# Kernel tuning notes

Hardware: AMD Instinct MI355X
Metric: run time of the kernel (lower is better)

The kernel has to match this reference:

```python
import math
import jax, jax.numpy as jnp
from jax import lax

D_MODEL = 1024
BATCH = 16
SEQ = 2048
DEPTH = 2
DEC_BATCH = 16
DEC_SEQ = 16
PAST_LEN = 1024

CHUNK = 64
Q_BLOCK = 128
N_EVEN = (DEPTH + 1) // 2
N_ODD = DEPTH // 2
EPS = 1e-6
NEG = -1e30
D_FF = 2816
A_HEADS = 8
A_HEAD_DIM = 64
A_PAST_CHUNKS = 8
A_BAND = (A_PAST_CHUNKS + 1) * CHUNK
A_REL_CLIP = 64
B_HEADS = 4
B_HEAD_DIM = 64
T5_BUCKETS = 32
T5_MAX_DIST = 128
C_HEADS = 16
C_NOPE = 64
C_ROPE = 32
C_V = 64
C_Q_LORA = 384
C_KV_LORA = 256
ROPE_THETA = 10000.0

A_W = A_HEADS * A_HEAD_DIM
B_W = B_HEADS * 2 * B_HEAD_DIM
E_IN_W = 3 * A_W + 3 * B_W
E_OUT_W = A_W + B_W
C_IN_W = C_Q_LORA + C_KV_LORA + C_ROPE


F32 = jnp.float32


def rmsnorm(x, g):
    x32 = x.astype(F32)
    y = x32 * lax.rsqrt(jnp.mean(x32 * x32, axis=-1, keepdims=True) + EPS)
    return (y * g.astype(F32)).astype(x.dtype)


def swiglu_ffn(x, g, w_gu, w_down):
    h = rmsnorm(x, g) @ w_gu
    gate, up = jnp.split(h, 2, axis=-1)
    return (jax.nn.silu(gate) * up) @ w_down


def masked_softmax(logits, mask):
    return jax.nn.softmax(jnp.where(mask, logits, NEG), axis=-1)


def chunk_causal_mask(q_pos, k_pos):
    return (k_pos[None, :] // CHUNK) <= (q_pos[:, None] // CHUNK)


def t5_bucket(rel):
    nb = T5_BUCKETS // 2
    max_exact = nb // 2
    ret = jnp.where(rel > 0, nb, 0)
    n = jnp.abs(rel)
    n_f = jnp.maximum(n, 1).astype(F32)
    large = max_exact + (jnp.log(n_f / max_exact) / math.log(T5_MAX_DIST / max_exact)
                         * (nb - max_exact)).astype(jnp.int32)
    large = jnp.minimum(large, nb - 1)
    return ret + jnp.where(n < max_exact, n, large)


def rope(x, pos):
    half = x.shape[-1] // 2
    inv = ROPE_THETA ** (-jnp.arange(half, dtype=F32) / half)
    ang = pos.astype(F32)[:, None] * inv[None, :]
    cos = jnp.cos(ang)[None, :, None, :]
    sin = jnp.sin(ang)[None, :, None, :]
    x32 = x.astype(F32)
    x1, x2 = x32[..., :half], x32[..., half:]
    return jnp.concatenate([x1 * cos - x2 * sin, x1 * sin + x2 * cos], axis=-1).astype(x.dtype)


def sweep_queries(fn, n_q, *q_arrays):
    def blk(i):
        start = i * Q_BLOCK
        qs = [lax.dynamic_slice_in_dim(a, start, Q_BLOCK, axis=1) for a in q_arrays]
        return fn(start + jnp.arange(Q_BLOCK), *qs)
    out = lax.map(blk, jnp.arange(n_q // Q_BLOCK))
    out = jnp.moveaxis(out, 0, 1)
    return out.reshape((out.shape[0], n_q) + out.shape[3:])


def a_attend(q, k, v, q_pos, k_pos, rel_table):
    logits = jnp.einsum('bqhd,bkhd->bhqk', q, k, preferred_element_type=F32) * (A_HEAD_DIM ** -0.5)
    rel = jnp.clip(q_pos[:, None] - k_pos[None, :], -A_REL_CLIP, A_REL_CLIP) + A_REL_CLIP
    logits = logits + rel_table[:, rel].astype(F32)
    qc, kc = q_pos[:, None] // CHUNK, k_pos[None, :] // CHUNK
    mask = (k_pos[None, :] >= 0) & (kc <= qc) & (kc >= qc - A_PAST_CHUNKS)
    p = masked_softmax(logits, mask)
    return jnp.einsum('bhqk,bkhd->bqhd', p.astype(v.dtype), v)


def a_prompt(q, k, v, rel_table):
    b, s = q.shape[:2]
    pad = A_PAST_CHUNKS * CHUNK
    kp = jnp.pad(k, ((0, 0), (pad, 0), (0, 0), (0, 0)))
    vp = jnp.pad(v, ((0, 0), (pad, 0), (0, 0), (0, 0)))

    def one_chunk(c):
        start = c * CHUNK
        qc = lax.dynamic_slice_in_dim(q, start, CHUNK, axis=1)
        kb = lax.dynamic_slice_in_dim(kp, start, A_BAND, axis=1)
        vb = lax.dynamic_slice_in_dim(vp, start, A_BAND, axis=1)
        q_pos = start + jnp.arange(CHUNK)
        k_pos = start - pad + jnp.arange(A_BAND)
        return a_attend(qc, kb, vb, q_pos, k_pos, rel_table)

    out = lax.map(one_chunk, jnp.arange(s // CHUNK))
    return jnp.moveaxis(out, 0, 1).reshape(b, s, A_HEADS, A_HEAD_DIM)


def a_sample(q, k, v, cache_k, cache_v, q_pos, rel_table):
    n_c = cache_k.shape[1]
    k_all = jnp.concatenate([cache_k, k], axis=1)
    v_all = jnp.concatenate([cache_v, v], axis=1)
    k_pos = jnp.concatenate([PAST_LEN - n_c + jnp.arange(n_c), q_pos])
    return a_attend(q, k_all, v_all, q_pos, k_pos, rel_table)


def diff_lambda(lq1, lk1, lq2, lk2, lam_init):
    return (jnp.exp(jnp.sum(lq1.astype(F32) * lk1.astype(F32)))
            - jnp.exp(jnp.sum(lq2.astype(F32) * lk2.astype(F32))) + lam_init)


def b_attend(q, k, v, q_pos, k_pos, t5_table, lam):
    q2 = q.reshape(q.shape[:3] + (2, B_HEAD_DIM))
    k2 = k.reshape(k.shape[:3] + (2, B_HEAD_DIM))
    logits = jnp.einsum('bqhmd,bkhmd->bhmqk', q2, k2, preferred_element_type=F32) * (B_HEAD_DIM ** -0.5)
    bias = t5_table[t5_bucket(k_pos[None, :] - q_pos[:, None])]
    logits = logits + jnp.transpose(bias, (2, 0, 1))[:, None].astype(F32)
    p = masked_softmax(logits, chunk_causal_mask(q_pos, k_pos))
    w = p[:, :, 0] - lam * p[:, :, 1]
    return jnp.einsum('bhqk,bkhe->bqhe', w.astype(v.dtype), v)


def even_project(h, w_in):
    b, s, _ = h.shape
    cuts = [A_W, 2 * A_W, 3 * A_W, 3 * A_W + B_W, 3 * A_W + 2 * B_W]
    aq, ak, av, bq, bk, bv = jnp.split(h @ w_in, cuts, axis=-1)
    ra = lambda t: t.reshape(b, s, A_HEADS, A_HEAD_DIM)
    rb = lambda t: t.reshape(b, s, B_HEADS, 2 * B_HEAD_DIM)
    return ra(aq), ra(ak), ra(av), rb(bq), rb(bk), rb(bv)


def even_merge(a_out, b_out, lam_init, subln_g, w_out):
    b, s = a_out.shape[:2]
    b_n = rmsnorm(b_out, subln_g) * (1.0 - lam_init)
    o = jnp.concatenate([a_out.reshape(b, s, A_W), b_n.reshape(b, s, B_W)], axis=-1)
    return o @ w_out


def c_project(h, pos, w_in, g_q, g_kv, w_q_up):
    b, s, _ = h.shape
    cq, ckv, kr = jnp.split(h @ w_in, [C_Q_LORA, C_Q_LORA + C_KV_LORA], axis=-1)
    q = (rmsnorm(cq, g_q) @ w_q_up).reshape(b, s, C_HEADS, C_NOPE + C_ROPE)
    q_nope = q[..., :C_NOPE]
    q_rope = rope(q[..., C_NOPE:], pos)
    ckv = rmsnorm(ckv, g_kv)
    kr = rope(kr[:, :, None, :], pos)[:, :, 0, :]
    return q_nope, q_rope, ckv, kr


def c_expand(c_kv, w_kv_up):
    b, k, _ = c_kv.shape
    kv = (c_kv @ w_kv_up).reshape(b, k, C_HEADS, C_NOPE + C_V)
    return kv[..., :C_NOPE], kv[..., C_NOPE:]


def c_attend(q_nope, q_rope, k_nope, v, k_rope, q_pos, k_pos):
    scale = (C_NOPE + C_ROPE) ** -0.5
    logits = (jnp.einsum('bqhd,bkhd->bhqk', q_nope, k_nope, preferred_element_type=F32)
              + jnp.einsum('bqhr,bkr->bhqk', q_rope, k_rope, preferred_element_type=F32)) * scale
    p = masked_softmax(logits, chunk_causal_mask(q_pos, k_pos))
    return jnp.einsum('bhqk,bkhd->bqhd', p.astype(v.dtype), v)


def setup_inputs(seed: int = 0) -> dict:
    key = jax.random.key(seed)
    ks = iter(jax.random.split(key, 40))
    nrm = lambda shape, scale: jax.random.normal(next(ks), shape, F32) * scale
    gain = lambda shape: 1.0 + 0.01 * jax.random.normal(next(ks), shape, F32)
    a_cache = min(A_PAST_CHUNKS * CHUNK, PAST_LEN)
    return {
        'x_prompt': nrm((BATCH, SEQ, D_MODEL), 1.0),
        'x_sample': nrm((DEC_BATCH, DEC_SEQ, D_MODEL), 1.0),
        'cache_a_k': nrm((N_EVEN, DEC_BATCH, a_cache, A_HEADS, A_HEAD_DIM), 1.0),
        'cache_a_v': nrm((N_EVEN, DEC_BATCH, a_cache, A_HEADS, A_HEAD_DIM), 1.0),
        'cache_b_k': nrm((N_EVEN, DEC_BATCH, PAST_LEN, B_HEADS, 2 * B_HEAD_DIM), 1.0),
        'cache_b_v': nrm((N_EVEN, DEC_BATCH, PAST_LEN, B_HEADS, 2 * B_HEAD_DIM), 1.0),
        'cache_c_kv': nrm((N_ODD, DEC_BATCH, PAST_LEN, C_KV_LORA), 1.0),
        'cache_c_kr': nrm((N_ODD, DEC_BATCH, PAST_LEN, C_ROPE), 1.0),
        't5_bias': nrm((T5_BUCKETS, B_HEADS), 0.2),
        'ffn1_norm': gain((DEPTH, D_MODEL)),
        'ffn1_w_gu': nrm((DEPTH, D_MODEL, 2 * D_FF), D_MODEL ** -0.5),
        'ffn1_w_down': nrm((DEPTH, D_FF, D_MODEL), D_FF ** -0.5),
        'mix_norm': gain((DEPTH, D_MODEL)),
        'ffn2_norm': gain((DEPTH, D_MODEL)),
        'ffn2_w_gu': nrm((DEPTH, D_MODEL, 2 * D_FF), D_MODEL ** -0.5),
        'ffn2_w_down': nrm((DEPTH, D_FF, D_MODEL), D_FF ** -0.5),
        'e_w_in': nrm((N_EVEN, D_MODEL, E_IN_W), D_MODEL ** -0.5),
        'a_rel_bias': nrm((N_EVEN, A_HEADS, 2 * A_REL_CLIP + 1), 0.2),
        'b_lambda_q1': nrm((N_EVEN, B_HEAD_DIM), 0.1),
        'b_lambda_k1': nrm((N_EVEN, B_HEAD_DIM), 0.1),
        'b_lambda_q2': nrm((N_EVEN, B_HEAD_DIM), 0.1),
        'b_lambda_k2': nrm((N_EVEN, B_HEAD_DIM), 0.1),
        'b_subln': gain((N_EVEN, 2 * B_HEAD_DIM)),
        'e_w_out': nrm((N_EVEN, E_OUT_W, D_MODEL), E_OUT_W ** -0.5),
        'c_w_in': nrm((N_ODD, D_MODEL, C_IN_W), D_MODEL ** -0.5),
        'c_q_norm': gain((N_ODD, C_Q_LORA)),
        'c_kv_norm': gain((N_ODD, C_KV_LORA)),
        'c_w_q_up': nrm((N_ODD, C_Q_LORA, C_HEADS * (C_NOPE + C_ROPE)), C_Q_LORA ** -0.5),
        'c_w_kv_up': nrm((N_ODD, C_KV_LORA, C_HEADS * (C_NOPE + C_V)), C_KV_LORA ** -0.5),
        'c_w_out': nrm((N_ODD, C_HEADS * C_V, D_MODEL), (C_HEADS * C_V) ** -0.5),
        'final_norm': gain((D_MODEL,)),
    }


def reference(x_prompt, x_sample, cache_a_k, cache_a_v, cache_b_k, cache_b_v, cache_c_kv, cache_c_kr,
              t5_bias, ffn1_norm, ffn1_w_gu, ffn1_w_down, mix_norm, ffn2_norm, ffn2_w_gu, ffn2_w_down,
              e_w_in, a_rel_bias, b_lambda_q1, b_lambda_k1, b_lambda_q2, b_lambda_k2, b_subln, e_w_out,
              c_w_in, c_q_norm, c_kv_norm, c_w_q_up, c_w_kv_up, c_w_out, final_norm):
    yp, ys = x_prompt, x_sample
    seq, t_new = x_prompt.shape[1], x_sample.shape[1]
    pos_p = jnp.arange(seq)
    pos_s = PAST_LEN + jnp.arange(t_new)
    pos_all_s = jnp.arange(PAST_LEN + t_new)
    a_keep = min(A_PAST_CHUNKS * CHUNK, seq)
    pak, pav, pbk, pbv, pckv, pckr = [], [], [], [], [], []
    sak, sav, sbk, sbv, sckv, sckr = [], [], [], [], [], []

    for layer in range(DEPTH):
        yp = yp + 0.5 * swiglu_ffn(yp, ffn1_norm[layer], ffn1_w_gu[layer], ffn1_w_down[layer])
        ys = ys + 0.5 * swiglu_ffn(ys, ffn1_norm[layer], ffn1_w_gu[layer], ffn1_w_down[layer])
        hp = rmsnorm(yp, mix_norm[layer])
        hs = rmsnorm(ys, mix_norm[layer])
# ... rest of the reference not shown
```

## Files before the change

### kernel.hip

```cpp
#include <hip/hip_runtime.h>
#include <cstdio>
#include <cstdint>
namespace pg8 {
#define PG8_LAS __attribute__((address_space(3)))
typedef unsigned short bf16_t;
typedef short bf16x8 __attribute__((ext_vector_type(8)));
typedef float f32x4 __attribute__((ext_vector_type(4)));
typedef unsigned u32x4 __attribute__((ext_vector_type(4)));
constexpr int BM = 256, BK = 64, HALF = 128, HTB = HALF * BK * 2  , STAGE_BYTES = 8 * HTB, NXCD = 8, WGM = 8;

__host__ __device__ __forceinline__ int lds_byte(int r, int c) { const int st = (r >> 4) * 2 + (c >> 5), rr = r & 15, cc = c & 31, ob = rr * 64 + cc * 2; return st * 1024 + (ob ^ (((ob >> 9) & 1) << 5)); }
__host__ __device__ __forceinline__ void stage_rc(int b, int& R, int& C) { const int st = b / 1024, sb = b % 1024, swz = sb ^ (((sb >> 9) & 1) << 5); R = (st >> 1) * 16 + swz / 64; C = (st & 1) * 32 + (swz % 64) / 2; }
__host__ __device__ __forceinline__ int perm32(int rho) { const int n = rho >> 4, i = rho & 15; return 8 * (i >> 2) + 4 * n + (i & 3); }

struct Unit { int pm, pn; };
struct Gemm { const bf16_t* A; const bf16_t* Bt; int M, N, K; };

struct StaticOrder {
    int nM, nN, nwg, G, c;
    __host__ __device__ void init(int M, int N, int G_, int c_) { nM = M / BM; nN = N / BM; nwg = nM * nN; G = G_; c = c_; }
    __host__ __device__ bool next(int i, Unit& u) const {
        const long L = (long)i * G + c; if (L >= nwg) return false;
        int wgid = (int)L; { const int q = nwg / NXCD, r = nwg % NXCD, xcd = wgid % NXCD, off = wgid / NXCD; wgid = (xcd < r ? xcd * (q + 1) : r * (q + 1) + (xcd - r) * q) + off; }
        const int nig = WGM * nN, gid = wgid / nig, fm = gid * WGM, gsz = (nM - fm) < WGM ? (nM - fm) : WGM;
// ... 475 lines not shown
        const float rs = rs_sample(ssps, srow); f32x4 o;
#pragma unroll
        for (int j = 0; j < 4; ++j) { const float g = acc[0][j] * rs, up = acc[1][j] * rs; o[j] = g * __builtin_amdgcn_rcpf(1.0f + __expf(-g)) * up; }
        u32x2 w; w.x = cvt_pk_bf16(o[0], o[1]); w.y = cvt_pk_bf16(o[2], o[3]);
        *(u32x2*)(act + (size_t)(TP + srow) * FF + cg * 16 + 4 * kq) = w;
    }
};
struct SkSwiglu4 { static __device__ __forceinline__ int brow(int cgp, int g) { const int cg = 2 * cgp + (g >> 1); return 256 * (cg >> 3) + 16 * (cg & 7) + 128 * (g & 1); }
    bf16_t* act; const float* ssps;
    __device__ __forceinline__ void operator()(const f32x4 (&acc)[4], int srow, int cgp, int kq) const {
        const float rs = rs_sample(ssps, srow);
#pragma unroll
        for (int q = 0; q < 2; ++q) { f32x4 o;
#pragma unroll
            for (int j = 0; j < 4; ++j) { const float g = acc[2 * q][j] * rs, up = acc[2 * q + 1][j] * rs; o[j] = g * __builtin_amdgcn_rcpf(1.0f + __expf(-g)) * up; }
            u32x2 w; w.x = cvt_pk_bf16(o[0], o[1]); w.y = cvt_pk_bf16(o[2], o[3]);
            *(u32x2*)(act + (size_t)(TP + srow) * FF + (2 * cgp + q) * 16 + 4 * kq) = w; }
    }
};
struct SkResid { static __device__ __forceinline__ int brow(int cg, int) { return 16 * cg; }
    float* x; bf16_t* xb; float* ssps; float alpha;
    __device__ __forceinline__ void operator()(const f32x4 (&acc)[1], int srow, int cg, int kq) const {
        bf16_t* xp = xb + (size_t)(TP + srow) * D + cg * 16 + 4 * kq;
        const u32x2 w0 = *(const u32x2*)xp; f32x4 a;
        a[0] = __uint_as_float(w0.x << 16); a[1] = __uint_as_float(w0.x & 0xffff0000u); a[2] = __uint_as_float(w0.y << 16); a[3] = __uint_as_float(w0.y & 0xffff0000u);
        a += acc[0] * alpha;
        u32x2 w; w.x = cvt_pk_bf16(a[0], a[1]); w.y = cvt_pk_bf16(a[2], a[3]);
        *(u32x2*)xp = w;
        float ss = (a[0] * a[0] + a[1] * a[1]) + (a[2] * a[2] + a[3] * a[3]);
        ss += __shfl_xor(ss, 16); ss += __shfl_xor(ss, 32);
        if (kq == 0) ssps[(size_t)srow * 64 + cg] = ss;
    }
};
struct SkIn0 { static __device__ __forceinline__ int brow(int cg, int) { return 16 * cg; }
    const float* ssps; unsigned char* ws; float* out;
    __device__ __forceinline__ void operator()(const f32x4 (&acc)[1], int srow, int cg, int kq) const {
        const int sec = cg >> 5, cs = (cg & 31) * 16 + 4 * kq, b_ = srow >> 4, t = srow & 15;
        const float sc = rs_sample(ssps, srow) * ((sec == 0 || sec == 3) ? QS_AB : 1.0f);
        const f32x4 a = acc[0] * sc;
        u32x2 w; w.x = cvt_pk_bf16(a[0], a[1]); w.y = cvt_pk_bf16(a[2], a[3]);
        *(u32x2*)((bf16_t*)(ws + WS_QA + (size_t)sec * QKV_SZ) + (size_t)(TP + srow) * 512 + cs) = w;
        if (sec == 0 || sec == 3) return;
        const size_t so = (sec == 1) ? O_SAK : (sec == 2) ? O_SAV : (sec == 4) ? O_SBK : O_SBV;
        *(f32x4*)(out + so + (size_t)srow * 512 + cs) = a;
        bf16_t* cat = (sec == 1) ? (bf16_t*)(ws + WS_KAS) + ((size_t)b_ * KA_ROWS + 512 + t) * 512
                    : (sec == 2) ? (bf16_t*)(ws + WS_VAS) + ((size_t)b_ * KA_ROWS + 512 + t) * 512
                    : (sec == 4) ? (bf16_t*)(ws + WS_KBS) + ((size_t)b_ * KB_ROWS + 1024 + t) * 512
                                 : (bf16_t*)(ws + WS_VBS) + ((size_t)b_ * KB_ROWS + 1024 + t) * 512;
        *(u32x2*)(cat + cs) = w;
    }
};
struct SkIn1 { static __device__ __forceinline__ int brow(int cg, int) { return 16 * cg; }
    const float* ssps; unsigned char* ws; float* out;
    __device__ __forceinline__ void operator()(const f32x4 (&acc)[1], int srow, int cg, int kq) const {
        const f32x4 a = acc[0] * rs_sample(ssps, srow);
        float ss = (a[0] * a[0] + a[1] * a[1]) + (a[2] * a[2] + a[3] * a[3]);
        ss += __shfl_xor(ss, 16); ss += __shfl_xor(ss, 32);
        if (cg < 40 && kq == 0) ((float*)(ws + WS_SSCS))[(size_t)srow * 40 + cg] = ss;
        const int c = cg * 16 + 4 * kq;
        if (cg < 24) { u32x2 w; w.x = cvt_pk_bf16(a[0], a[1]); w.y = cvt_pk_bf16(a[2], a[3]); *(u32x2*)((bf16_t*)(ws + WS_CQ) + (size_t)(TP + srow) * 384 + c) = w; }
        else if (cg < 40) *(f32x4*)(out + O_SCKV + (size_t)srow * 256 + (c - 384)) = a;
        else *(f32x4*)(out + O_SCKR + (size_t)srow * 32 + (c - 640)) = a;
    }
};
struct SkPlain { static __device__ __forceinline__ int brow(int cg, int) { return 16 * cg; }
    bf16_t* O; int ldc;
    __device__ __forceinline__ void operator()(const f32x4 (&acc)[1], int srow, int cg, int kq) const {
        u32x2 w; w.x = cvt_pk_bf16(acc[0][0], acc[0][1]); w.y = cvt_pk_bf16(acc[0][2], acc[0][3]);
        *(u32x2*)(O + (size_t)srow * ldc + cg * 16 + 4 * kq) = w;
    }
};
struct SkKvHead { static __device__ __forceinline__ int brow(int cg, int) { return 16 * cg; }
// ... 133 lines not shown
    convert_rows(in[5], (bf16_t*)(ws + WS_VBS), NB * 1024, 512, 1024, KB_ROWS, 0);
    {
        float* rope = (float*)(ws + WS_ROPE);
        for (int e = opq_bid() * 512 + tid; e < 2048 * 16; e += gridDim.x * 512) {
            const int pos = e >> 4, i = e & 15;
            const float inv = expf(-(float)i * (9.210340371976184f / 16.0f));
            const float ang = (float)pos * inv;
            const float k = rintf(ang * 0.15915494309189535f);
            float r = fmaf(-k, 6.28125f, ang); r = fmaf(-k, 1.9353071795864769e-3f, r);
            rope[2 * e] = __cosf(r); rope[2 * e + 1] = __sinf(r);
        }
    }
}

__device__ __forceinline__ void prologue_l1(const Params& P, int vb, int nb) {
    unsigned char* ws = P.ws;
    convert_rows(P.in[6], (bf16_t*)(ws + WS_CKVN), NB * 1024, 256, 1024, PAST + NEW, TP, vb, nb);
    bf16_t* krb = (bf16_t*)(ws + WS_KRB); const float* src = P.in[7];
    for (long c = (long)vb * 512 + opq_tid(); c < (long)NB * 1024 * 4; c += (long)nb * 512) {
        const int r = (int)(c >> 2), c8 = (int)(c & 3);
        const f32x4 a = *(const f32x4*)(src + (size_t)r * 32 + c8 * 4), b = *(const f32x4*)(src + (size_t)r * 32 + 16 + c8 * 4);
        const size_t dr = (size_t)TP + (size_t)(r >> 10) * (PAST + NEW) + (r & 1023);
        u32x4 w; w.x = cvt_pk_bf16(a[0], b[0]); w.y = cvt_pk_bf16(a[1], b[1]); w.z = cvt_pk_bf16(a[2], b[2]); w.w = cvt_pk_bf16(a[3], b[3]);
        *(u32x4*)(krb + dr * 32 + c8 * 8) = w;
    }
}

__device__ __forceinline__ void thin_l1(const Params& P) {
    unsigned char* ws = P.ws;
    const int tid = opq_tid(), lane = tid & 63, gw = opq_bid() * 8 + (tid >> 6), nw = gridDim.x * 8;
    const float* ssc = (const float*)(ws + WS_SSC); const float* gkv = P.in[26]; const float* rope = (const float*)(ws + WS_ROPE);
    bf16_t* ckvn = (bf16_t*)(ws + WS_CKVN); bf16_t* krb = (bf16_t*)(ws + WS_KRB);
    const f32x4 g = *(const f32x4*)(gkv + lane * 4);
    for (int row = gw; row < MT; row += nw) {
        const bool sample = row >= TP; const int sr = row - TP;
        float* ckv = sample ? P.out + O_SCKV + (size_t)sr * 256 : P.out + O_PCKV + (size_t)row * 256;
        float* kr = sample ? P.out + O_SCKR + (size_t)sr * 32 : P.out + O_PCKR + (size_t)row * 32;
        const size_t dr = sample ? (size_t)TP + (size_t)(sr >> 4) * (PAST + NEW) + PAST + (sr & 15) : (size_t)row;
        const int pos = sample ? PAST + (sr & 15) : (row & 2047);
        const float rs = sample ? rs_from((const float*)(ws + WS_SSCS) + (size_t)sr * 40 + 24, 4, 1.0f / 256.0f) : rs_from(ssc + (size_t)row * 24 + 12, 2, 1.0f / 256.0f);
        f32x4 v = *(const f32x4*)(ckv + lane * 4); v = v * rs * g;
        *(f32x4*)(ckv + lane * 4) = v;
        u32x2 w; w.x = cvt_pk_bf16(v[0], v[1]); w.y = cvt_pk_bf16(v[2], v[3]);
        *(u32x2*)(ckvn + dr * 256 + lane * 4) = w;
        if (lane < 16) {
            const float x1 = kr[lane], x2 = kr[16 + lane];
            const float c = rope[((size_t)pos * 16 + lane) * 2], s = rope[((size_t)pos * 16 + lane) * 2 + 1];
            const float y1 = x1 * c - x2 * s, y2 = x1 * s + x2 * c;
            kr[lane] = y1; kr[16 + lane] = y2;
            *(unsigned*)(krb + dr * 32 + 2 * lane) = cvt_pk_bf16(y1, y2);
        }
    }
}

__device__ __forceinline__ void final_norm(const Params& P) {
    const int tid = opq_tid(), lane = tid & 63, gw = opq_bid() * 8 + (tid >> 6), nw = gridDim.x * 8;
    const float* ssp = (const float*)(P.ws + WS_SSP); const float* g = P.in[30]; float* x = P.out; const bf16_t* xbf = (const bf16_t*)(P.ws + WS_XB);
    for (int row = gw; row < MT; row += nw) {
        const float rs = row >= TP ? rs_sample((const float*)(P.ws + WS_SSPS), row - TP) : rs_from(ssp + (size_t)row * 16, 4, 1.0f / 1024.0f);
#pragma unroll
        for (int i = 0; i < 2; ++i) {
            const int c = (lane + i * 64) * 8;
            f32x4 a, b; unpack8(*(const u32x4*)(xbf + (size_t)row * D + c), a, b);
            const f32x4 g0 = *(const f32x4*)(g + c), g1 = *(const f32x4*)(g + c + 4);
            st_nt(x + (size_t)row * D + c, a * rs * g0); st_nt(x + (size_t)row * D + c + 4, b * rs * g1);
        }
    }
}

struct KVSrc { const bf16_t* k; long kp; const bf16_t* k2; long k2p; const bf16_t* v; long vp; };
typedef short v4i16_t __attribute__((ext_vector_type(4)));
__device__ __forceinline__ s16x4 vtr(const LAS unsigned char* p) { return __builtin_bit_cast(s16x4, __builtin_amdgcn_ds_read_tr16_b64_v4i16((LAS v4i16_t*)p)); }

constexpr int ATT_TAB = 0, ATT_BUF = 1024;

template <int DQK, int DV, bool BIAS, int TK>
__device__ __forceinline__ void flash_pass(LAS unsigned char* lds, const KVSrc& S, int uc0, int uc1, int wc0, int wc1, int nkeys,
                                           const bf16x8 (&qf)[DQK / 16], int qpos, int qpos_w0, int kpos0, f32x16 (&o)[DV / 32], float& m_run, float& l_run) {
    constexpr int KP = DQK * 2 + 16, VP = DV * 2 + 64, KBUF = TK * KP, VBUF = TK * VP, KCH = DQK / 8, VCH = DV / 8, NKI = TK * KCH / 512, NVI = TK * VCH / 512, NPB = TK / 32, NST = TK / 16;
    static_assert((TK == 64 || TK == 128) && TK * KCH % 512 == 0 && TK * VCH % 512 == 0 && ATT_BUF + 2 * (KBUF + VBUF) <= 131072, "attention tile geometry");
    const int tid = opq_tid(), lane = tid & 63, l31 = lane & 31, hi = lane >> 5;
    LAS unsigned char* kb0 = lds + ATT_BUF; LAS unsigned char* vb0 = lds + ATT_BUF + 2 * KBUF;
    const LAS float* tab = (const LAS float*)(lds + ATT_TAB);
    const int t0 = (uc0 * 64) / TK, t1 = (uc1 * 64 + TK - 1) / TK;
    if (t0 >= t1) return;
    const int klo = 64 * wc0, khi = (64 * wc1 < nkeys) ? 64 * wc1 : nkeys;
    const int w0 = klo / TK, w1 = khi > klo ? (khi + TK - 1) / TK : w0;
    u32x4 kreg[NKI], vreg[NVI];
#define ATT_LOAD(t) do { \
        _Pragma("unroll") for (int i = 0; i < NKI; ++i) { const int c = tid + i * 512; const int r = c / KCH, cc = c % KCH; const long kr = (long)(t) * TK + r; \
            const bf16_t* src = (DQK == 96 && cc >= 8) ? S.k2 + kr * S.k2p + (cc - 8) * 8 : S.k + kr * S.kp + cc * 8; kreg[i] = *(const u32x4*)src; } \
        _Pragma("unroll") for (int i = 0; i < NVI; ++i) { const int c = tid + i * 512; const int r = c / VCH, cc = c % VCH; vreg[i] = *(const u32x4*)(S.v + ((long)(t) * TK + r) * S.vp + cc * 8); } } while (0)
#define ATT_STORE(b) do { \
        _Pragma("unroll") for (int i = 0; i < NKI; ++i) { const int c = tid + i * 512; const int r = c / KCH, cc = c % KCH; *(LAS u32x4*)(kb0 + (b) * KBUF + r * KP + cc * 16) = kreg[i]; } \
        _Pragma("unroll") for (int i = 0; i < NVI; ++i) { const int c = tid + i * 512; const int r = c / VCH, cc = c % VCH; *(LAS u32x4*)(vb0 + (b) * VBUF + r * VP + cc * 16) = vreg[i]; } } while (0)
    ATT_LOAD(t0); ATT_STORE(0); __syncthreads();
    const bool young = __builtin_amdgcn_readfirstlane(tid) >= 256;
    if (young) __builtin_amdgcn_s_setprio(1);
    const int koff = l31 * KP + hi * 16;
    const int voff = (4 * hi + ((lane & 15) >> 2)) * VP + (16 * ((lane >> 4) & 1) + 4 * (lane & 3)) * 2;
    for (int t = t0; t < t1; ++t) {
        const int cur = (t - t0) & 1;
        ATT_LOAD((t + 1 < t1 ? t + 1 : t1 - 1));
        if (t >= w0 && t < w1) {
            const LAS unsigned char* kb = kb0 + cur * KBUF + koff; const LAS unsigned char* vb = vb0 + cur * VBUF + voff;
            f32x16 p[NPB];
#pragma unroll
            for (int q = 0; q < NPB; ++q)
#pragma unroll
                for (int r = 0; r < 16; ++r) p[q][r] = 0.f;
#pragma unroll
            for (int ks = 0; ks < DQK / 16; ++ks)
#pragma unroll
                for (int q = 0; q < NPB; ++q) {
                    const bf16x8 a = *(const LAS bf16x8*)(kb + q * 32 * KP + ks * 32);
                    p[q] = __builtin_amdgcn_mfma_f32_32x32x16_bf16(a, qf[ks], p[q], 0, 0, 0);
                }
            __builtin_amdgcn_sched_barrier(0);
            asm volatile("s_nop 15\n\ts_nop 15" ::: "memory");
            const int tk0 = t * TK;
            if (BIAS) {
                const int tkpos = kpos0 + tk0;
                if (qpos_w0 - (tkpos + TK - 64) >= 192) { const float c = tab[254];
#pragma unroll
                    for (int q = 0; q < NPB; ++q)
#pragma unroll
                        for (int r = 0; r < 16; ++r) p[q][r] += c; }
                else { const int base = qpos - (tkpos + 4 * hi) + 63;
#pragma unroll
                    for (int q = 0; q < NPB; ++q)
#pragma unroll
                        for (int r = 0; r < 16; ++r) { int i0 = base - ((r & 3) + 8 * (r >> 2)) - 32 * q; i0 = i0 > 254 ? 254 : i0; p[q][r] += tab[i0]; } }
            }
            if (tk0 < klo || tk0 + TK > khi) {
                asm volatile("" ::: "memory");
#pragma unroll
                for (int q = 0; q < NPB; ++q)
#pragma unroll
                    for (int r = 0; r < 16; ++r) { const int key = tk0 + 32 * q + 4 * hi + (r & 3) + 8 * (r >> 2); if (key < klo || key >= khi) p[q][r] = NEGBIG; }
            }
            float mxa = max3f(p[0][0], p[0][1], p[1][0]), mxb = max3f(p[0][2], p[0][3], p[1][1]); mxa = max3f(mxa, p[1][2], p[1][3]);
#pragma unroll
            for (int r = 4; r < 16; r += 4) { mxa = max3f(mxa, p[0][r], p[0][r + 1]); mxb = max3f(mxb, p[0][r + 2], p[0][r + 3]); mxa = max3f(mxa, p[1][r], p[1][r + 1]); mxb = max3f(mxb, p[1][r + 2], p[1][r + 3]); }
            if constexpr (NPB == 4) {
#pragma unroll
                for (int r = 0; r < 16; r += 4) { mxa = max3f(mxa, p[2][r], p[2][r + 1]); mxb = max3f(mxb, p[2][r + 2], p[2][r + 3]); mxa = max3f(mxa, p[3][r], p[3][r + 1]); mxb = max3f(mxb, p[3][r + 2], p[3][r + 3]); }
            }
            float mx = max3f(mxa, mxb, m_run);
            mx = max3f(mx, __shfl_xor(mx, 32), mx);
            const float mnew = mx, alpha = fast_exp2(m_run - mnew);
            const bool grew = __builtin_amdgcn_ballot_w64(mnew > m_run) != 0ull;
            m_run = mnew;
            typedef float f32x2v __attribute__((ext_vector_type(2)));
            const f32x2v mm = {mnew, mnew}; f32x2v sum2 = {0.f, 0.f};
#pragma unroll
            for (int q = 0; q < NPB; ++q)
#pragma unroll
                for (int r = 0; r < 16; r += 2) {
                    f32x2v a = (f32x2v){p[q][r], p[q][r + 1]} - mm;
                    a.x = fast_exp2(a.x); a.y = fast_exp2(a.y);
                    p[q][r] = a.x; p[q][r + 1] = a.y; sum2 += a;
                }
            const float sum = sum2.x + sum2.y;
            l_run = l_run * alpha + sum;
            if (grew) {
#pragma unroll
                for (int db = 0; db < DV / 32; ++db) o[db] *= alpha;
            }
            __builtin_amdgcn_sched_barrier(0);
            bf16x8 pf[NST];
#pragma unroll
            for (int s = 0; s < NST; ++s) {
                const int q = s >> 1, h8 = (s & 1) * 8; u32x4 w;
                w.x = cvtpk_c(p[q][h8 + 0], p[q][h8 + 1]); w.y = cvtpk_c(p[q][h8 + 2], p[q][h8 + 3]); w.z = cvtpk_c(p[q][h8 + 4], p[q][h8 + 5]); w.w = cvtpk_c(p[q][h8 + 6], p[q][h8 + 7]);
                pf[s] = __builtin_bit_cast(bf16x8, w);
            }
#pragma unroll
            for (int db = 0; db < DV / 32; ++db)
#pragma unroll
                for (int s = 0; s < NST; ++s) {
                    const s16x4 lo = vtr(vb + (16 * s) * VP + db * 64), hh = vtr(vb + (16 * s + 8) * VP + db * 64);
                    const bf16x8 vf = (bf16x8){lo[0], lo[1], lo[2], lo[3], hh[0], hh[1], hh[2], hh[3]};
                    o[db] = __builtin_amdgcn_mfma_f32_32x32x16_bf16(vf, pf[s], o[db], 0, 0, 0);
                    if ((s & 3) == 3) __builtin_amdgcn_sched_barrier(0);
                }
        }
        ATT_STORE(cur ^ 1);
#ifdef PROBE_STAGE2
        ATT_LOAD((t + 1 < t1 ? t + 1 : t1 - 1)); asm volatile("" ::: "memory"); ATT_STORE(cur ^ 1);
#endif
        __syncthreads();
    }
    if (young) __builtin_amdgcn_s_setprio(0);
#undef ATT_LOAD
#undef ATT_STORE
}

template <int NQF> __device__ __forceinline__ void load_q(bf16x8 (&qf)[NQF], const bf16_t* qrow, int hi) {
#pragma unroll
    for (int ks = 0; ks < NQF; ++ks) qf[ks] = *(const bf16x8*)(qrow + 16 * ks + 8 * hi);
}
template <int NDB> __device__ __forceinline__ void store_o(bf16_t* orow, const f32x16 (&o)[NDB], float inv, int hi, bool valid) {
    if (!valid) return;
#pragma unroll
    for (int db = 0; db < NDB; ++db)
#pragma unroll
        for (int g = 0; g < 4; ++g) {
            u32x2 w; w.x = cvt_pk_bf16(o[db][4 * g] * inv, o[db][4 * g + 1] * inv); w.y = cvt_pk_bf16(o[db][4 * g + 2] * inv, o[db][4 * g + 3] * inv);
            *(u32x2*)(orow + 32 * db + 8 * g + 4 * hi) = w;
        }
}

__device__ __forceinline__ int t5_bucket(int rel) {
    const int n = rel < 0 ? -rel : rel; int b;
    if (n < 8) b = n; else if (n < 12) b = 8; else if (n < 16) b = 9; else if (n < 23) b = 10; else if (n < 32) b = 11; else if (n < 46) b = 12; else if (n < 64) b = 13; else if (n < 91) b = 14; else b = 15;
    return b + (rel > 0 ? 16 : 0);
}

__device__ __forceinline__ void attn_a(LAS unsigned char* lds, const Params& P) {
    unsigned char* ws = P.ws; const int tid = opq_tid(), lane = tid & 63, w = tid >> 6, l31 = lane & 31, hi = lane >> 5;
    bf16_t* O = (bf16_t*)(ws + WS_O); const bf16_t* QA = (const bf16_t*)(ws + WS_QA);
    LAS float* tab = (LAS float*)(lds + ATT_TAB);
    for (int u0 = opq_bid(); u0 < 1024 + 256; u0 += gridDim.x) {
        if (u0 >= 1024 && (((u0 - 1024) >> 3) & 1) == 0) continue;
        const int u = u0 >= 1024 ? 1024 + (((u0 - 1024) >> 4) * 8 + ((u0 - 1024) & 7)) : u0;
        const bool sample = u >= 1024; int b, h, qb = 0;
// ... 42 lines not shown
        if (!sample) { const int r = u >> 8, c = u & 255, xc = c & 7, j = c >> 3; const int bhm = (xc * 8 + (j >> 2)) * 2 + ((j >> 1) & 1), p2 = j & 1; qb = p2 == 0 ? (r == 0 ? 0 : r == 1 ? 7 : r == 2 ? 2 : 5) : (r == 0 ? 1 : r == 1 ? 6 : r == 2 ? 3 : 4); b = bhm >> 3; h = (bhm >> 1) & 3; mp = bhm & 1; }
        else { const int s = u - 1024; b = s >> 3; h = (s >> 1) & 3; mp = s & 1; }
        if (tid < 256) tab[tid] = P.in[8][t5_bucket(63 - tid) * 4 + h] * LOG2E;
        int t0, t1, w0, w1, nkeys, qpos, qpos_w0; long qrow; bool valid; size_t kbase; const bf16_t *kp, *vp;
        if (!sample) {
            kbase = (size_t)b * SEQ * 512 + h * 128; kp = (const bf16_t*)(ws + WS_KB); vp = (const bf16_t*)(ws + WS_VB);
            const int c0 = qb * 4, cw = c0 + (w >> 1);
            t0 = 0; t1 = c0 + 4; w0 = 0; w1 = cw + 1; nkeys = SEQ;
            qpos_w0 = qb * 256 + (w >> 1) * 64; qpos = qb * 256 + w * 32 + l31; qrow = (long)b * SEQ + qpos; valid = true;
        } else {
            kbase = (size_t)b * KB_ROWS * 512 + h * 128; kp = (const bf16_t*)(ws + WS_KBS); vp = (const bf16_t*)(ws + WS_VBS);
            t0 = 0; t1 = 17; w0 = 0; w1 = (w == 0) ? 17 : 0; nkeys = PAST + NEW;
            qpos_w0 = PAST; qpos = PAST + (l31 & 15); qrow = (long)TP + b * NEW + (l31 & 15); valid = (w == 0) && l31 < 16;
        }
        KVSrc S{kp + kbase + mp * 64, 512, nullptr, 0, vp + kbase, 512};
        bf16x8 qf[4]; load_q<4>(qf, QB + qrow * 512 + h * 128 + mp * 64, hi);
        f32x16 o[4];
#pragma unroll
        for (int db = 0; db < 4; ++db)
#pragma unroll
            for (int r = 0; r < 16; ++r) o[db][r] = 0.f;
        float m_run = NEGBIG, l_run = 0.f;
        flash_pass<64, 128, true, 64>(lds, S, t0, t1, w0, w1, nkeys, qf, qpos, qpos_w0, 0, o, m_run, l_run);
        l_run += __shfl_xor(l_run, 32);
        store_o<4>(mp == 0 ? O + qrow * 1024 + 512 + h * 128 : OT1 + qrow * 512 + h * 128, o, 1.0f / l_run, hi, valid);
    }
}
__device__ __forceinline__ void combine_b(const Params& P) {
    unsigned char* ws = P.ws; const int tid = opq_tid(), lane = tid & 63, gw = opq_bid() * 8 + (tid >> 6), nw = gridDim.x * 8;
    bf16_t* O = (bf16_t*)(ws + WS_O); const bf16_t* OT1 = (const bf16_t*)(ws + WS_OT1);
    const float lam = diff_lambda(P), lam_init = 0.2f;
    const int h = lane >> 4, e = (lane & 15) * 8;
    const f32x4 g0 = *(const f32x4*)(P.in[22] + e), g1 = *(const f32x4*)(P.in[22] + e + 4);
    for (int row = gw; row < MT; row += nw) {
        bf16_t* op = O + (size_t)row * 1024 + 512 + h * 128 + e;
        f32x4 a0, b0, a1, b1; unpack8(*(const u32x4*)op, a0, b0); unpack8(*(const u32x4*)(OT1 + (size_t)row * 512 + h * 128 + e), a1, b1);
        a0 -= a1 * lam; b0 -= b1 * lam;
        float ss = (a0[0] * a0[0] + a0[1] * a0[1]) + (a0[2] * a0[2] + a0[3] * a0[3]) + (b0[0] * b0[0] + b0[1] * b0[1]) + (b0[2] * b0[2] + b0[3] * b0[3]);
        ss += __shfl_xor(ss, 1); ss += __shfl_xor(ss, 2); ss += __shfl_xor(ss, 4); ss += __shfl_xor(ss, 8);
        const float rs = rsqrtf(ss * (1.0f / 128.0f) + EPS) * (1.0f - lam_init);
        *(u32x4*)op = pack8(a0 * rs * g0, b0 * rs * g1);
    }
}

__device__ __forceinline__ void attn_c(LAS unsigned char* lds, const Params& P) {
    unsigned char* ws = P.ws; const int tid = opq_tid(), lane = tid & 63, w = tid >> 6, l31 = lane & 31, hi = lane >> 5;
    bf16_t* O = (bf16_t*)(ws + WS_O); const bf16_t* QC = (const bf16_t*)(ws + WS_QC);
    const bf16_t* KVC = (const bf16_t*)(ws + WS_KVC); const bf16_t* KRB = (const bf16_t*)(ws + WS_KRB);
    for (int u = opq_bid(); u < 2048 + 256; u += gridDim.x) {
        const bool sample = u >= 2048; int b, h, qb = 0;
        if (!sample) { const int r = u >> 8, c = u & 255, xc = c & 7, j = c >> 3; const int bh = (r >> 1) * 64 + xc * 8 + (j >> 2), m4 = j & 3; qb = (r & 1) ? 7 - m4 : m4; b = bh >> 4; h = bh & 15; }
        else { const int s = u - 2048; b = s >> 4; h = s & 15; }
        int t0, t1, w0, w1, nkeys, qpos, qpos_w0; long qrow, krow0; bool valid;
        if (!sample) {
            krow0 = (long)b * SEQ; const int c0 = qb * 4, cw = c0 + (w >> 1);
            t0 = 0; t1 = c0 + 4; w0 = 0; w1 = cw + 1; nkeys = SEQ;
            qpos_w0 = qb * 256 + (w >> 1) * 64; qpos = qb * 256 + w * 32 + l31; qrow = (long)b * SEQ + qpos; valid = true;
        } else {
            krow0 = (long)TP + (long)b * (PAST + NEW);
            t0 = 0; t1 = 17; w0 = 0; w1 = (w == 0) ? 17 : 0; nkeys = PAST + NEW;
            qpos_w0 = PAST; qpos = PAST + (l31 & 15); qrow = (long)TP + b * NEW + (l31 & 15); valid = (w == 0) && l31 < 16;
        }
        const bf16_t* kvh = sample ? KVC + KVC_S_OFF + ((size_t)(b * 16 + h) * KC_ROWS) * 128 : KVC + ((size_t)(b * 16 + h) * SEQ) * 128;
        KVSrc S{kvh, 128, KRB + krow0 * 32, 32, kvh + 64, 128};
        bf16x8 qf[6]; load_q<6>(qf, QC + qrow * 1536 + h * 96, hi);
        f32x16 o[2];
#pragma unroll
        for (int db = 0; db < 2; ++db)
#pragma unroll
            for (int r = 0; r < 16; ++r) o[db][r] = 0.f;
        float m_run = NEGBIG, l_run = 0.f;
        flash_pass<96, 64, false, 128>(lds, S, t0, t1, w0, w1, nkeys, qf, qpos, qpos_w0, 0, o, m_run, l_run);
        l_run += __shfl_xor(l_run, 32);
        store_o<2>(O + qrow * 1024 + h * 64, o, 1.0f / l_run, hi, valid);
// ... 52 lines not shown
        if (old + 1u == (gen + 1u) * nloc) {
            __builtin_amdgcn_fence(__ATOMIC_RELEASE, "agent");
            asm volatile("s_waitcnt vmcnt(0)" ::: "memory");
            const unsigned og = xb_add(&bar[XB_TOP], 1u);
            const unsigned tg = og / nx;
            if (og + 1u == (tg + 1u) * nx) xb_add(&bar[XB_TOPGEN], 1u);
            else XB_SPIN(xb_ld(&bar[XB_TOPGEN]) == tg, bar);
            __builtin_amdgcn_fence(__ATOMIC_ACQUIRE, "agent");
            xb_add(&bar[XB_XGEN(b.x)], 1u);
            asm volatile("s_waitcnt vmcnt(0)" ::: "memory");
        } else {
            XB_SPIN(xb_ld(&bar[XB_XGEN(b.x)]) == gen, bar);
            __builtin_amdgcn_fence(__ATOMIC_ACQUIRE, "agent");
            asm volatile("s_waitcnt vmcnt(0)" ::: "memory");
        }
    }
    __syncthreads();
}


constexpr int N_PHASES = 18;
__global__ void __launch_bounds__(512, 2) fwd_megakernel(Params P) {
    extern __shared__ __attribute__((aligned(16))) unsigned char lds_raw[];
    LAS unsigned char* lds = (LAS unsigned char*)lds_raw;
    cg::grid_group grid = cg::this_grid();
    unsigned char* ws = P.ws; float* x = P.out;
    bf16_t* xb = (bf16_t*)(ws + WS_XB); float* ssp = (float*)(ws + WS_SSP); float* ssps = (float*)(ws + WS_SSPS); bf16_t* act = (bf16_t*)(ws + WS_ACT); bf16_t* O = (bf16_t*)(ws + WS_O);
    const int lo = P.ph_lo, hi = P.ph_hi;
    volatile LAS unsigned* bst = (volatile LAS unsigned*)(lds + 131072);
    if (threadIdx.x < 2) bst[threadIdx.x] = 0u;
    __syncthreads();
    XcdBarrier bar = xcd_barrier_post((unsigned*)(ws + WS_CTL), bst);
#define PH(k) if (lo <= (k) && (k) < hi)
#define SEAM(k) if (lo <= (k) && (k) + 1 < hi) { if ((k) == 0) grid.sync(); else xcd_barrier(bar); }
    PH(0) { prologue(lds, P);
#ifdef PROBE_PRO2
        prologue(lds, P);
#endif
    } SEAM(0)
#define WGU(i) ((const bf16_t*)(ws + W_GU + (size_t)(i) * W_GU_SZ))
#define WDN(i) ((const bf16_t*)(ws + W_DN + (size_t)(i) * W_DN_SZ))
    PH(1) { skinny_gemm<4, 4>(xb + (size_t)TP * D, WGU(0), D, FF / 32, SkSwiglu4{act, ssps}); run_gemm(lds, xb, WGU(0), TP, 2 * FF, D, EpiSwiglu{act, ssp});
#ifdef PROBE_UP2
        skinny_gemm<4, 4>(xb + (size_t)TP * D, WGU(0), D, FF / 32, SkSwiglu4{act, ssps}); run_gemm(lds, xb, WGU(0), TP, 2 * FF, D, EpiSwiglu{act, ssp});
#endif
    } SEAM(1)
    PH(2) {
#ifdef PROBE_DN2
        skinny_gemm<1, 11>(act + (size_t)TP * FF, WDN(0), FF, D / 16, SkResid{x, xb, ssps, 0.25f}); run_gemm(lds, act, WDN(0), TP, D, FF, EpiResid{x, xb, ssp, 0.25f});
        skinny_gemm<1, 11>(act + (size_t)TP * FF, WDN(0), FF, D / 16, SkResid{x, xb, ssps, 0.25f}); run_gemm(lds, act, WDN(0), TP, D, FF, EpiResid{x, xb, ssp, 0.25f});
#else
        skinny_gemm<1, 11, SkResid, 2>(act + (size_t)TP * FF, WDN(0), FF, D / 16, SkResid{x, xb, ssps, 0.5f}, 0, lds); run_gemm(lds, act, WDN(0), TP, D, FF, EpiResid{x, xb, ssp, 0.5f});
#endif
 } SEAM(2)
    PH(3) { skinny_gemm<1, 8>(xb + (size_t)TP * D, (const bf16_t*)(ws + W_IN0), D, 192, SkIn0{ssps, ws, P.out}); run_gemm(lds, xb, (const bf16_t*)(ws + W_IN0), TP, 3072, D, EpiIn0{ssp, ws, P.out}); } SEAM(3)
    PH(4) {
#ifndef DIS_A
        attn_a(lds, P);
#endif
#ifndef DIS_B
        attn_b(lds, P);
#endif
#ifdef PROBE_ATT2
        attn_a(lds, P); attn_b(lds, P);
#endif
        if (hi > 5) { xcd_barrier(bar); combine_b(P); }
    } SEAM(4)
    PH(5) { skinny_gemm<1, 4, SkResid, 2>(O + (size_t)TP * D, (const bf16_t*)(ws + W_OUT0), D, D / 16, SkResid{x, xb, ssps, 1.0f}, 0, lds); run_gemm(lds, O, (const bf16_t*)(ws + W_OUT0), TP, D, D, EpiResid{x, xb, ssp, 1.0f}); } SEAM(5)
    PH(6) { skinny_gemm<4, 4>(xb + (size_t)TP * D, WGU(1), D, FF / 32, SkSwiglu4{act, ssps}); run_gemm(lds, xb, WGU(1), TP, 2 * FF, D, EpiSwiglu{act, ssp});
#ifdef PROBE_UP2
        skinny_gemm<4, 4>(xb + (size_t)TP * D, WGU(1), D, FF / 32, SkSwiglu4{act, ssps}); run_gemm(lds, xb, WGU(1), TP, 2 * FF, D, EpiSwiglu{act, ssp});
#endif
    } SEAM(6)
    PH(7) {
#ifdef PROBE_DN2
        skinny_gemm<1, 11>(act + (size_t)TP * FF, WDN(1), FF, D / 16, SkResid{x, xb, ssps, 0.25f}); run_gemm(lds, act, WDN(1), TP, D, FF, EpiResid{x, xb, ssp, 0.25f});
        skinny_gemm<1, 11>(act + (size_t)TP * FF, WDN(1), FF, D / 16, SkResid{x, xb, ssps, 0.25f}); run_gemm(lds, act, WDN(1), TP, D, FF, EpiResid{x, xb, ssp, 0.25f});
#else
        skinny_gemm<1, 11, SkResid, 2>(act + (size_t)TP * FF, WDN(1), FF, D / 16, SkResid{x, xb, ssps, 0.5f}, 0, lds); run_gemm(lds, act, WDN(1), TP, D, FF, EpiResid{x, xb, ssp, 0.5f});
#endif
 } SEAM(7)
    PH(8) { skinny_gemm<4, 4>(xb + (size_t)TP * D, WGU(2), D, FF / 32, SkSwiglu4{act, ssps}); run_gemm(lds, xb, WGU(2), TP, 2 * FF, D, EpiSwiglu{act, ssp});
#ifdef PROBE_UP2
        skinny_gemm<4, 4>(xb + (size_t)TP * D, WGU(2), D, FF / 32, SkSwiglu4{act, ssps}); run_gemm(lds, xb, WGU(2), TP, 2 * FF, D, EpiSwiglu{act, ssp});
#endif
    } SEAM(8)
    PH(9) {
#ifdef PROBE_DN2
// ... 71 lines not shown
```

Before: 3.894 ms.

## Batch row loads in thin kernels, lazy softmax rescale, drop setprio and grid sync

```diff
diff --git a/kernel.hip b/kernel.hip
--- a/kernel.hip
+++ b/kernel.hip
@@ -531,12 +531,13 @@
         if (kq == 0) ssps[(size_t)srow * 64 + cg] = ss;
     }
 };
-struct SkIn0 { static __device__ __forceinline__ int brow(int cg, int) { return 16 * cg; }
+struct SkIn0 { static __device__ __forceinline__ int brow(int cgp, int g) { return 16 * (2 * cgp + g); }
     const float* ssps; unsigned char* ws; float* out;
-    __device__ __forceinline__ void operator()(const f32x4 (&acc)[1], int srow, int cg, int kq) const {
+    __device__ __forceinline__ void operator()(const f32x4 (&acc)[2], int srow, int cgp, int kq) const { one(acc[0], srow, 2 * cgp, kq); one(acc[1], srow, 2 * cgp + 1, kq); }
+    __device__ __forceinline__ void one(const f32x4 acc0, int srow, int cg, int kq) const {
         const int sec = cg >> 5, cs = (cg & 31) * 16 + 4 * kq, b_ = srow >> 4, t = srow & 15;
         const float sc = rs_sample(ssps, srow) * ((sec == 0 || sec == 3) ? QS_AB : 1.0f);
-        const f32x4 a = acc[0] * sc;
+        const f32x4 a = acc0 * sc;
         u32x2 w; w.x = cvt_pk_bf16(a[0], a[1]); w.y = cvt_pk_bf16(a[2], a[3]);
         *(u32x2*)((bf16_t*)(ws + WS_QA + (size_t)sec * QKV_SZ) + (size_t)(TP + srow) * 512 + cs) = w;
         if (sec == 0 || sec == 3) return;
@@ -736,23 +737,34 @@
     const float* ssc = (const float*)(ws + WS_SSC); const float* gkv = P.in[26]; const float* rope = (const float*)(ws + WS_ROPE);
     bf16_t* ckvn = (bf16_t*)(ws + WS_CKVN); bf16_t* krb = (bf16_t*)(ws + WS_KRB);
     const f32x4 g = *(const f32x4*)(gkv + lane * 4);
-    for (int row = gw; row < MT; row += nw) {
-        const bool sample = row >= TP; const int sr = row - TP;
-        float* ckv = sample ? P.out + O_SCKV + (size_t)sr * 256 : P.out + O_PCKV + (size_t)row * 256;
-        float* kr = sample ? P.out + O_SCKR + (size_t)sr * 32 : P.out + O_PCKR + (size_t)row * 32;
-        const size_t dr = sample ? (size_t)TP + (size_t)(sr >> 4) * (PAST + NEW) + PAST + (sr & 15) : (size_t)row;
-        const int pos = sample ? PAST + (sr & 15) : (row & 2047);
-        const float rs = sample ? rs_from((const float*)(ws + WS_SSCS) + (size_t)sr * 40 + 24, 4, 1.0f / 256.0f) : rs_from(ssc + (size_t)row * 24 + 12, 2, 1.0f / 256.0f);
-        f32x4 v = *(const f32x4*)(ckv + lane * 4); v = v * rs * g;
-        *(f32x4*)(ckv + lane * 4) = v;
-        u32x2 w; w.x = cvt_pk_bf16(v[0], v[1]); w.y = cvt_pk_bf16(v[2], v[3]);
-        *(u32x2*)(ckvn + dr * 256 + lane * 4) = w;
-        if (lane < 16) {
-            const float x1 = kr[lane], x2 = kr[16 + lane];
-            const float c = rope[((size_t)pos * 16 + lane) * 2], s = rope[((size_t)pos * 16 + lane) * 2 + 1];
-            const float y1 = x1 * c - x2 * s, y2 = x1 * s + x2 * c;
-            kr[lane] = y1; kr[16 + lane] = y2;
-            *(unsigned*)(krb + dr * 32 + 2 * lane) = cvt_pk_bf16(y1, y2);
+    constexpr int NR = 4;
+    for (int row0 = gw; row0 < MT; row0 += NR * nw) {
+        float* ckv[NR]; float* kr[NR]; size_t dr[NR]; float rs[NR]; f32x4 v[NR]; float x1[NR], x2[NR], cc[NR], sn[NR]; bool ok[NR];
+#pragma unroll
+        for (int q = 0; q < NR; ++q) {
+            const int row = row0 + q * nw; ok[q] = row < MT; const int rw = ok[q] ? row : 0;
+            const bool sample = rw >= TP; const int sr = rw - TP;
+            ckv[q] = sample ? P.out + O_SCKV + (size_t)sr * 256 : P.out + O_PCKV + (size_t)rw * 256;
+            kr[q] = sample ? P.out + O_SCKR + (size_t)sr * 32 : P.out + O_PCKR + (size_t)rw * 32;
+            dr[q] = sample ? (size_t)TP + (size_t)(sr >> 4) * (PAST + NEW) + PAST + (sr & 15) : (size_t)rw;
+            const int pos = sample ? PAST + (sr & 15) : (rw & 2047);
+            rs[q] = sample ? rs_from((const float*)(ws + WS_SSCS) + (size_t)sr * 40 + 24, 4, 1.0f / 256.0f) : rs_from(ssc + (size_t)rw * 24 + 12, 2, 1.0f / 256.0f);
+            v[q] = *(const f32x4*)(ckv[q] + lane * 4);
+            x1[q] = kr[q][lane & 15]; x2[q] = kr[q][16 + (lane & 15)];
+            cc[q] = rope[((size_t)pos * 16 + (lane & 15)) * 2]; sn[q] = rope[((size_t)pos * 16 + (lane & 15)) * 2 + 1];
+        }
+#pragma unroll
+        for (int q = 0; q < NR; ++q) {
+            if (!ok[q]) continue;
+            const f32x4 o = v[q] * rs[q] * g;
+            *(f32x4*)(ckv[q] + lane * 4) = o;
+            u32x2 w; w.x = cvt_pk_bf16(o[0], o[1]); w.y = cvt_pk_bf16(o[2], o[3]);
+            *(u32x2*)(ckvn + dr[q] * 256 + lane * 4) = w;
+            if (lane < 16) {
+                const float y1 = x1[q] * cc[q] - x2[q] * sn[q], y2 = x1[q] * sn[q] + x2[q] * cc[q];
+                kr[q][lane] = y1; kr[q][16 + lane] = y2;
+                *(unsigned*)(krb + dr[q] * 32 + 2 * lane) = cvt_pk_bf16(y1, y2);
+            }
         }
     }
 }
@@ -799,8 +811,6 @@
         _Pragma("unroll") for (int i = 0; i < NKI; ++i) { const int c = tid + i * 512; const int r = c / KCH, cc = c % KCH; *(LAS u32x4*)(kb0 + (b) * KBUF + r * KP + cc * 16) = kreg[i]; } \
         _Pragma("unroll") for (int i = 0; i < NVI; ++i) { const int c = tid + i * 512; const int r = c / VCH, cc = c % VCH; *(LAS u32x4*)(vb0 + (b) * VBUF + r * VP + cc * 16) = vreg[i]; } } while (0)
     ATT_LOAD(t0); ATT_STORE(0); __syncthreads();
-    const bool young = __builtin_amdgcn_readfirstlane(tid) >= 256;
-    if (young) __builtin_amdgcn_s_setprio(1);
     const int koff = l31 * KP + hi * 16;
     const int voff = (4 * hi + ((lane & 15) >> 2)) * VP + (16 * ((lane >> 4) & 1) + 4 * (lane & 3)) * 2;
     for (int t = t0; t < t1; ++t) {
@@ -850,11 +860,15 @@
 #pragma unroll
                 for (int r = 0; r < 16; r += 4) { mxa = max3f(mxa, p[2][r], p[2][r + 1]); mxb = max3f(mxb, p[2][r + 2], p[2][r + 3]); mxa = max3f(mxa, p[3][r], p[3][r + 1]); mxb = max3f(mxb, p[3][r + 2], p[3][r + 3]); }
             }
-            float mx = max3f(mxa, mxb, m_run);
-            mx = max3f(mx, __shfl_xor(mx, 32), mx);
-            const float mnew = mx, alpha = fast_exp2(m_run - mnew);
-            const bool grew = __builtin_amdgcn_ballot_w64(mnew > m_run) != 0ull;
-            m_run = mnew;
+            float mt = max3f(mxa, mxb, mxa);
+            mt = max3f(mt, __shfl_xor(mt, 32), mt);
+            float alpha = 1.0f;
+            if (__builtin_amdgcn_ballot_w64(mt > m_run + 8.0f) != 0ull) {
+                const float mnew = max3f(m_run, mt, mt); alpha = fast_exp2(m_run - mnew); m_run = mnew;
+#pragma unroll
+                for (int db = 0; db < DV / 32; ++db) o[db] *= alpha;
+            }
+            const float mnew = m_run;
             typedef float f32x2v __attribute__((ext_vector_type(2)));
             const f32x2v mm = {mnew, mnew}; f32x2v sum2 = {0.f, 0.f};
 #pragma unroll
@@ -867,10 +881,6 @@
                 }
             const float sum = sum2.x + sum2.y;
             l_run = l_run * alpha + sum;
-            if (grew) {
-#pragma unroll
-                for (int db = 0; db < DV / 32; ++db) o[db] *= alpha;
-            }
             __builtin_amdgcn_sched_barrier(0);
             bf16x8 pf[NST];
 #pragma unroll
@@ -895,7 +905,6 @@
 #endif
         __syncthreads();
     }
-    if (young) __builtin_amdgcn_s_setprio(0);
 #undef ATT_LOAD
 #undef ATT_STORE
 }
@@ -1004,14 +1013,20 @@
     const float lam = diff_lambda(P), lam_init = 0.2f;
     const int h = lane >> 4, e = (lane & 15) * 8;
     const f32x4 g0 = *(const f32x4*)(P.in[22] + e), g1 = *(const f32x4*)(P.in[22] + e + 4);
-    for (int row = gw; row < MT; row += nw) {
-        bf16_t* op = O + (size_t)row * 1024 + 512 + h * 128 + e;
-        f32x4 a0, b0, a1, b1; unpack8(*(const u32x4*)op, a0, b0); unpack8(*(const u32x4*)(OT1 + (size_t)row * 512 + h * 128 + e), a1, b1);
-        a0 -= a1 * lam; b0 -= b1 * lam;
-        float ss = (a0[0] * a0[0] + a0[1] * a0[1]) + (a0[2] * a0[2] + a0[3] * a0[3]) + (b0[0] * b0[0] + b0[1] * b0[1]) + (b0[2] * b0[2] + b0[3] * b0[3]);
-        ss += __shfl_xor(ss, 1); ss += __shfl_xor(ss, 2); ss += __shfl_xor(ss, 4); ss += __shfl_xor(ss, 8);
-        const float rs = rsqrtf(ss * (1.0f / 128.0f) + EPS) * (1.0f - lam_init);
-        *(u32x4*)op = pack8(a0 * rs * g0, b0 * rs * g1);
+    constexpr int NR = 4;
+    for (int row0 = gw; row0 < MT; row0 += NR * nw) {
+        u32x4 w0[NR], w1[NR];
+#pragma unroll
+        for (int q = 0; q < NR; ++q) { const int row = row0 + q * nw < MT ? row0 + q * nw : 0;
+            w0[q] = *(const u32x4*)(O + (size_t)row * 1024 + 512 + h * 128 + e); w1[q] = *(const u32x4*)(OT1 + (size_t)row * 512 + h * 128 + e); }
+#pragma unroll
+        for (int q = 0; q < NR; ++q) { const int row = row0 + q * nw; if (row >= MT) continue;
+            f32x4 a0, b0, a1, b1; unpack8(w0[q], a0, b0); unpack8(w1[q], a1, b1);
+            a0 -= a1 * lam; b0 -= b1 * lam;
+            float ss = (a0[0] * a0[0] + a0[1] * a0[1]) + (a0[2] * a0[2] + a0[3] * a0[3]) + (b0[0] * b0[0] + b0[1] * b0[1]) + (b0[2] * b0[2] + b0[3] * b0[3]);
+            ss += __shfl_xor(ss, 1); ss += __shfl_xor(ss, 2); ss += __shfl_xor(ss, 4); ss += __shfl_xor(ss, 8);
+            const float rs = rsqrtf(ss * (1.0f / 128.0f) + EPS) * (1.0f - lam_init);
+            *(u32x4*)(O + (size_t)row * 1024 + 512 + h * 128 + e) = pack8(a0 * rs * g0, b0 * rs * g1); }
     }
 }
 
@@ -1130,7 +1145,8 @@
     __syncthreads();
     XcdBarrier bar = xcd_barrier_post((unsigned*)(ws + WS_CTL), bst);
 #define PH(k) if (lo <= (k) && (k) < hi)
-#define SEAM(k) if (lo <= (k) && (k) + 1 < hi) { if ((k) == 0) grid.sync(); else xcd_barrier(bar); }
+#define SEAM(k) if (lo <= (k) && (k) + 1 < hi) { xcd_barrier(bar); }
+    if (lo < 0) grid.sync();
     PH(0) { prologue(lds, P);
 #ifdef PROBE_PRO2
         prologue(lds, P);
@@ -1151,7 +1167,7 @@
         skinny_gemm<1, 11, SkResid, 2>(act + (size_t)TP * FF, WDN(0), FF, D / 16, SkResid{x, xb, ssps, 0.5f}, 0, lds); run_gemm(lds, act, WDN(0), TP, D, FF, EpiResid{x, xb, ssp, 0.5f});
 #endif
  } SEAM(2)
-    PH(3) { skinny_gemm<1, 8>(xb + (size_t)TP * D, (const bf16_t*)(ws + W_IN0), D, 192, SkIn0{ssps, ws, P.out}); run_gemm(lds, xb, (const bf16_t*)(ws + W_IN0), TP, 3072, D, EpiIn0{ssp, ws, P.out}); } SEAM(3)
+    PH(3) { skinny_gemm<2, 8>(xb + (size_t)TP * D, (const bf16_t*)(ws + W_IN0), D, 96, SkIn0{ssps, ws, P.out}); run_gemm(lds, xb, (const bf16_t*)(ws + W_IN0), TP, 3072, D, EpiIn0{ssp, ws, P.out}); } SEAM(3)
     PH(4) {
 #ifndef DIS_A
         attn_a(lds, P);
```

Measured after the change: 3.823 ms. No clear change (-1.8%).
